# Kernel tuning notes

Measured on AMD Instinct MI355X. Metric: run time of the kernel, lower is better.

## Reference

```python
"""Hybrid interleaved decoder trunk: 4 layers, each = adaLN-modulated macaron block
  x += 0.5 * g1 * SwiGLU(mod(RMSNorm(x)))
  x +=       g2 * Mixer_i(mod(RMSNorm(x)))   Mixer_i = A (i even) / B (i odd)
  x += 0.5 * g3 * SwiGLU(mod(RMSNorm(x)))
A: causal sliding-window (128) grouped-query attention with learned per-head sinks,
   per-head QK RMSNorm and full-head-dim rotary, evaluated in banded 128-blocks.
B: short gated convolution y = W_out(B * conv3(C * v)), [B|C|v] = W_in x, causal depthwise width 3.
Inputs: x (BATCH, SEQ, D_MODEL) f32, c (BATCH, D_MODEL) f32, positions (BATCH, SEQ) int32, plus weights.
Output: (BATCH, SEQ, D_MODEL).
"""
import jax, jax.numpy as jnp
from jax import lax

D_MODEL = 1024
BATCH = 16
SEQ = 2048
DEPTH = 4

N_MIXERS = 2
N_HEADS = 16
N_KV_HEADS = 4
HEAD_DIM = D_MODEL // N_HEADS
GROUP = N_HEADS // N_KV_HEADS
QKV_DIM = (N_HEADS + 2 * N_KV_HEADS) * HEAD_DIM
WINDOW = 128
BLOCK = 128
ROPE_THETA = 10000.0
CONV_WIDTH = 3
D_FF = 2816
N_SUBLAYERS = 3
N_ADA = 3 * N_SUBLAYERS
EPS = 1e-6
N_ATTN_LAYERS = (DEPTH + 1) // 2
N_CONV_LAYERS = DEPTH // 2


def rms_norm(x, gain):
    xf = x.astype(jnp.float32)
    y = xf * lax.rsqrt(jnp.mean(xf * xf, axis=-1, keepdims=True) + EPS)
    return (y * gain.astype(jnp.float32)).astype(x.dtype)


def modulate(h, shift, scale):
    return h * (1.0 + scale[:, None, :]) + shift[:, None, :]


def swiglu(h, w_up, w_down):
    gate, up = jnp.split(h @ w_up, 2, axis=-1)
    return (jax.nn.silu(gate) * up) @ w_down


def rope_tables(positions, dtype):
    inv_freq = ROPE_THETA ** (-jnp.arange(0, HEAD_DIM, 2, dtype=jnp.float32) / HEAD_DIM)
    ang = positions.astype(jnp.float32)[..., None] * inv_freq
    return jnp.cos(ang)[:, :, None, :].astype(dtype), jnp.sin(ang)[:, :, None, :].astype(dtype)


def apply_rope(t, cos, sin):
    t1, t2 = jnp.split(t, 2, axis=-1)
    return jnp.concatenate([t1 * cos - t2 * sin, t2 * cos + t1 * sin], axis=-1)


def swa_sink_attention(h, cos, sin, w_qkv, b_qkv, q_gain, k_gain, sinks, w_o, b_o):
    b, s, _ = h.shape
    nb = s // BLOCK
    qkv = h @ w_qkv + b_qkv
    q, k, v = jnp.split(qkv, [N_HEADS * HEAD_DIM, (N_HEADS + N_KV_HEADS) * HEAD_DIM], axis=-1)
    q = q.reshape(b, s, N_HEADS, HEAD_DIM)
    k = k.reshape(b, s, N_KV_HEADS, HEAD_DIM)
    v = v.reshape(b, s, N_KV_HEADS, HEAD_DIM)
    q = apply_rope(rms_norm(q, q_gain), cos, sin)
    k = apply_rope(rms_norm(k, k_gain), cos, sin)
    qb = q.reshape(b, nb, BLOCK, N_KV_HEADS, GROUP, HEAD_DIM)

    def banded(t):
        tb = t.reshape(b, nb, BLOCK, N_KV_HEADS, HEAD_DIM)
        prev = jnp.pad(tb[:, :-1], ((0, 0), (1, 0), (0, 0), (0, 0), (0, 0)))
        return jnp.concatenate([prev, tb], axis=2)

    kb, vb = banded(k), banded(v)
    scores = jnp.einsum('bnqkgd,bnskd->bnkgqs', qb, kb,
                        preferred_element_type=jnp.float32) * (HEAD_DIM ** -0.5)
    blk = jnp.arange(nb)[:, None, None] * BLOCK
    q_pos = blk + jnp.arange(BLOCK)[None, :, None]
    k_pos = blk - BLOCK + jnp.arange(2 * BLOCK)[None, None, :]
    rel = q_pos - k_pos
    mask = (rel >= 0) & (rel < WINDOW) & (k_pos >= 0)
    scores = jnp.where(mask[None, :, None, None], scores, -jnp.inf)
    sink = jnp.broadcast_to(sinks.astype(jnp.float32).reshape(1, 1, N_KV_HEADS, GROUP, 1, 1),
                            scores.shape[:-1] + (1,))
    probs = jax.nn.softmax(jnp.concatenate([scores, sink], axis=-1), axis=-1)[..., :-1]
    out = jnp.einsum('bnkgqs,bnskd->bnqkgd', probs.astype(vb.dtype), vb)
    return out.reshape(b, s, N_HEADS * HEAD_DIM) @ w_o + b_o


def short_gated_conv(h, w_in, conv_w, w_out):
    gb, gc, v = jnp.split(h @ w_in, 3, axis=-1)
    u = gc * v
    conv = lax.conv_general_dilated(
        u, conv_w[:, None, :], window_strides=(1,), padding=[(CONV_WIDTH - 1, 0)],
        dimension_numbers=('NWC', 'WIO', 'NWC'), feature_group_count=D_MODEL)
    return (gb * conv) @ w_out


def setup_inputs(seed: int = 0) -> dict:
    key = jax.random.key(seed)
    ks = jax.random.split(key, 20)
    f32 = jnp.float32
    d = D_MODEL
    nrm = lambda k, shape, fan_in: jax.random.normal(k, shape, f32) * (fan_in ** -0.5)
    x = jax.random.normal(ks[0], (BATCH, SEQ, d), f32)
    c = jax.random.normal(ks[1], (BATCH, d), f32)
    positions = (jnp.arange(SEQ, dtype=jnp.int32)[None, :]
                 + jax.random.randint(ks[2], (BATCH, 1), 0, 4096, dtype=jnp.int32))
    norm_gain = 1.0 + 0.05 * jax.random.normal(ks[3], (DEPTH, N_SUBLAYERS, d), f32)
    w_ada = nrm(ks[4], (DEPTH, d, N_ADA * d), d)
    b_ada = 0.02 * jax.random.normal(ks[5], (DEPTH, N_ADA * d), f32)
    w_ffn_up = nrm(ks[6], (DEPTH, 2, d, 2 * D_FF), d)
    w_ffn_down = nrm(ks[7], (DEPTH, 2, D_FF, d), D_FF)
    attn_w_qkv = nrm(ks[8], (N_ATTN_LAYERS, d, QKV_DIM), d)
    attn_b_qkv = 0.02 * jax.random.normal(ks[9], (N_ATTN_LAYERS, QKV_DIM), f32)
    attn_q_gain = 1.0 + 0.05 * jax.random.normal(ks[10], (N_ATTN_LAYERS, HEAD_DIM), f32)
    attn_k_gain = 1.0 + 0.05 * jax.random.normal(ks[11], (N_ATTN_LAYERS, HEAD_DIM), f32)
    attn_sinks = 0.5 * jax.random.normal(ks[12], (N_ATTN_LAYERS, N_HEADS), f32)
    attn_w_o = nrm(ks[13], (N_ATTN_LAYERS, N_HEADS * HEAD_DIM, d), N_HEADS * HEAD_DIM)
    attn_b_o = 0.02 * jax.random.normal(ks[14], (N_ATTN_LAYERS, d), f32)
    conv_w_in = nrm(ks[15], (N_CONV_LAYERS, d, 3 * d), d)
    conv_w = nrm(ks[16], (N_CONV_LAYERS, CONV_WIDTH, d), CONV_WIDTH)
    conv_w_out = nrm(ks[17], (N_CONV_LAYERS, d, d), d)
    return {"x": x, "c": c, "positions": positions, "norm_gain": norm_gain,
            "w_ada": w_ada, "b_ada": b_ada, "w_ffn_up": w_ffn_up, "w_ffn_down": w_ffn_down,
            "attn_w_qkv": attn_w_qkv, "attn_b_qkv": attn_b_qkv, "attn_q_gain": attn_q_gain,
            "attn_k_gain": attn_k_gain, "attn_sinks": attn_sinks, "attn_w_o": attn_w_o,
            "attn_b_o": attn_b_o, "conv_w_in": conv_w_in, "conv_w": conv_w,
            "conv_w_out": conv_w_out}


def reference(x, c, positions, norm_gain, w_ada, b_ada, w_ffn_up, w_ffn_down,
              attn_w_qkv, attn_b_qkv, attn_q_gain, attn_k_gain, attn_sinks, attn_w_o,
              attn_b_o, conv_w_in, conv_w, conv_w_out):
    cos, sin = rope_tables(positions, x.dtype)
    c_act = jax.nn.silu(c)
    for i in range(DEPTH):
        mod = c_act @ w_ada[i] + b_ada[i]
        sh1, sc1, g1, sh2, sc2, g2, sh3, sc3, g3 = jnp.split(mod, N_ADA, axis=-1)
        h = modulate(rms_norm(x, norm_gain[i, 0]), sh1, sc1)
        x = x + 0.5 * g1[:, None, :] * swiglu(h, w_ffn_up[i, 0], w_ffn_down[i, 0])
        h = modulate(rms_norm(x, norm_gain[i, 1]), sh2, sc2)
        j = i // N_MIXERS
        if i % N_MIXERS == 0:
            y = swa_sink_attention(h, cos, sin, attn_w_qkv[j], attn_b_qkv[j], attn_q_gain[j],
                                   attn_k_gain[j], attn_sinks[j], attn_w_o[j], attn_b_o[j])
        else:
            y = short_gated_conv(h, conv_w_in[j], conv_w[j], conv_w_out[j])
        x = x + g2[:, None, :] * y
        h = modulate(rms_norm(x, norm_gain[i, 2]), sh3, sc3)
        x = x + 0.5 * g3[:, None, :] * swiglu(h, w_ffn_up[i, 1], w_ffn_down[i, 1])
    return x
```

## Files before the change

### kernel.hip

```cpp
#include <hip/hip_runtime.h>
#include <hip/hip_cooperative_groups.h>
#include <cstdio>
#include <cstdint>
namespace cg = cooperative_groups;
namespace pg8 {
#define PG8_LAS __attribute__((address_space(3)))
typedef unsigned short bf16_t;
typedef short bf16x8 __attribute__((ext_vector_type(8)));
typedef float f32x4 __attribute__((ext_vector_type(4)));
typedef unsigned u32x4 __attribute__((ext_vector_type(4)));
constexpr int BM = 256, BK = 64, HALF = 128, HTB = HALF * BK * 2  , STAGE_BYTES = 8 * HTB, NXCD = 8, WGM = 8;

__host__ __device__ __forceinline__ int lds_byte(int r, int c) { const int st = (r >> 4) * 2 + (c >> 5), rr = r & 15, cc = c & 31, ob = rr * 64 + cc * 2; return st * 1024 + (ob ^ (((ob >> 9) & 1) << 5)); }
__host__ __device__ __forceinline__ void stage_rc(int b, int& R, int& C) { const int st = b / 1024, sb = b % 1024, swz = sb ^ (((sb >> 9) & 1) << 5); R = (st >> 1) * 16 + swz / 64; C = (st & 1) * 32 + (swz % 64) / 2; }
__host__ __device__ __forceinline__ int perm32(int rho) { const int n = rho >> 4, i = rho & 15; return 8 * (i >> 2) + 4 * n + (i & 3); }

struct Unit { int pm, pn; };
struct Gemm { const bf16_t* A; const bf16_t* Bt; int M, N, K; };

struct StaticOrder {
    int nM, nN, nwg, G, c;
    __host__ __device__ void init(int M, int N, int G_, int c_) { nM = M / BM; nN = N / BM; nwg = nM * nN; G = G_; c = c_; }
    __host__ __device__ bool next(int i, Unit& u) const {
        const long L = (long)i * G + c; if (L >= nwg) return false;
// ... 9 lines not shown
typedef __bf16 bf16x2_t __attribute__((ext_vector_type(2)));
__device__ __forceinline__ unsigned cvt_pk_bf16(float lo, float hi) { const f32x2 v = {lo, hi}; const bf16x2_t b = __builtin_convertvector(v, bf16x2_t); return __builtin_bit_cast(unsigned, b); }
typedef unsigned u32x2 __attribute__((ext_vector_type(2)));
#define PG8_GAS __attribute__((address_space(1)))
__device__ __forceinline__ f32x4 ld4(const float* p) { return *(const PG8_GAS f32x4*)p; }
__device__ __forceinline__ u32x4 ld4u(const void* p) { return *(const PG8_GAS u32x4*)p; }
__device__ __forceinline__ void st4f(float* p, f32x4 v) { *(PG8_GAS f32x4*)p = v; }
__device__ __forceinline__ void st4u(void* p, u32x4 v) { *(PG8_GAS u32x4*)p = v; }
__device__ __forceinline__ u32x4 pack8(f32x4 a, f32x4 b) { u32x4 w; w.x = cvt_pk_bf16(a[0], a[1]); w.y = cvt_pk_bf16(a[2], a[3]); w.z = cvt_pk_bf16(b[0], b[1]); w.w = cvt_pk_bf16(b[2], b[3]); return w; }
__device__ __forceinline__ float silu_f(float g) { return g * __builtin_amdgcn_rcpf(1.f + __builtin_amdgcn_exp2f(-1.44269504f * g)); }
__device__ __forceinline__ float rstd_of(float ss, float inv_n) { return 1.0f / sqrtf(ss * inv_n + 1e-6f); }
__device__ __forceinline__ float rstd_row(const float* rsp, int row) {
    const f32x4 a = ld4(rsp + (size_t)row * 16), b = ld4(rsp + (size_t)row * 16 + 4), c = ld4(rsp + (size_t)row * 16 + 8), d = ld4(rsp + (size_t)row * 16 + 12);
    const float s = (((a[0] + a[1]) + (a[2] + a[3])) + ((b[0] + b[1]) + (b[2] + b[3]))) + (((c[0] + c[1]) + (c[2] + c[3])) + ((d[0] + d[1]) + (d[2] + d[3])));
    return rstd_of(s, 1.f / 1024.f);
}

__device__ __forceinline__ void rstd8(const float* rsp, int row0, int fq, float (&r)[2][4]) {
    f32x4 p[2][4];
#pragma unroll
    for (int ai = 0; ai < 2; ++ai)
#pragma unroll
        for (int m = 0; m < 4; ++m) p[ai][m] = ld4(rsp + (size_t)(row0 + ai * 128 + m * 16) * 16 + 4 * fq);
#pragma unroll
    for (int ai = 0; ai < 2; ++ai)
#pragma unroll
        for (int m = 0; m < 4; ++m) { float s = (p[ai][m][0] + p[ai][m][1]) + (p[ai][m][2] + p[ai][m][3]); s += __shfl_xor(s, 16); s += __shfl_xor(s, 32);
            r[ai][m] = __builtin_amdgcn_rsqf(s * (1.f / 1024.f) + 1e-6f); }
}

struct EpiUp {
    static constexpr bool PERM = true, AFTER_DRAIN = false;
    bf16_t* O; const float* rowss; const float* sb; PG8_LAS float* rl; mutable int last_pm;
    __device__ __forceinline__ void operator()(const f32x4 (&acc)[2][2][4][2], const Unit& u, int wr, int wc, int fr, int fq) const {
        const int b = u.pm >> 3;
        const float* sbp = sb + (size_t)b * 5632 + u.pn * 256 + wc * 32 + 8 * fq;
        f32x4 sg[2], su[2];
#pragma unroll
        for (int n = 0; n < 2; ++n) { sg[n] = ld4(sbp + 4 * n); su[n] = ld4(sbp + 128 + 4 * n); }
        const int row0 = u.pm * 256 + wr * 64 + fr;
        bf16_t* ob = O + u.pn * 128 + wc * 32 + 8 * fq;
        float rr[2][4];
        PG8_LAS float* rw = rl + (wr * 4 + wc) * 128 + fr;
        if (u.pm != last_pm) {
            rstd8(rowss, row0, fq, rr);
            if (fq == 0) {
#pragma unroll
                for (int ai = 0; ai < 2; ++ai)
#pragma unroll
                    for (int m = 0; m < 4; ++m) rw[(ai * 4 + m) * 16] = rr[ai][m]; }
            last_pm = u.pm;
        } else {
#pragma unroll
            for (int ai = 0; ai < 2; ++ai)
#pragma unroll
                for (int m = 0; m < 4; ++m) rr[ai][m] = rw[(ai * 4 + m) * 16];
        }
#pragma unroll
        for (int ai = 0; ai < 2; ++ai)
#pragma unroll
            for (int m = 0; m < 4; ++m) {
                const int row = row0 + ai * 128 + m * 16; const float r = rr[ai][m]; const f32x2 r2 = {r, r};
                u32x4 w;
#pragma unroll
                for (int n = 0; n < 2; ++n) { const f32x4 ga = acc[ai][0][m][n], ua = acc[ai][1][m][n];
#pragma unroll
                    for (int h = 0; h < 2; ++h) {
                        const f32x2 g2 = (f32x2){ga[2 * h], ga[2 * h + 1]} * r2 + (f32x2){sg[n][2 * h], sg[n][2 * h + 1]};
                        const f32x2 u2 = (f32x2){ua[2 * h], ua[2 * h + 1]} * r2 + (f32x2){su[n][2 * h], su[n][2 * h + 1]};
                        const f32x2 t2 = g2 * (-1.44269504f);
                        f32x2 d2; d2.x = __builtin_amdgcn_exp2f(t2.x); d2.y = __builtin_amdgcn_exp2f(t2.y); d2 = d2 + 1.0f;
                        f32x2 q2; q2.x = __builtin_amdgcn_rcpf(d2.x); q2.y = __builtin_amdgcn_rcpf(d2.y);
                        const f32x2 a2 = (g2 * u2) * q2;
                        w[2 * n + h] = cvt_pk_bf16(a2.x, a2.y); } }
                st4u(ob + (size_t)row * 2816, w);
            }
    }
};

__device__ __forceinline__ f32x4 bf4_lo(u32x4 w) { f32x4 r; r[0] = __builtin_bit_cast(float, w[0] << 16); r[1] = __builtin_bit_cast(float, w[0] & 0xffff0000u); r[2] = __builtin_bit_cast(float, w[1] << 16); r[3] = __builtin_bit_cast(float, w[1] & 0xffff0000u); return r; }
__device__ __forceinline__ f32x4 bf4_hi(u32x4 w) { f32x4 r; r[0] = __builtin_bit_cast(float, w[2] << 16); r[1] = __builtin_bit_cast(float, w[2] & 0xffff0000u); r[2] = __builtin_bit_cast(float, w[3] << 16); r[3] = __builtin_bit_cast(float, w[3] & 0xffff0000u); return r; }
struct EpiResid {
    static constexpr bool PERM = true, AFTER_DRAIN = false;
    const void* base; void* out; int base_f32, out_f32; const float* gate; const float* bias;
    bf16_t* AP; const float* Gn; float* nrowss;
    __device__ __forceinline__ void operator()(const f32x4 (&acc)[2][2][4][2], const Unit& u, int wr, int wc, int fr, int fq) const {
        const int b = u.pm >> 3;
        const int col0 = u.pn * 256 + wc * 32 + 8 * fq;
        f32x4 gt[2][2], bs[2][2], G[2][2];
#pragma unroll
        for (int bj = 0; bj < 2; ++bj)
#pragma unroll
            for (int n = 0; n < 2; ++n) { const int c = col0 + 128 * bj + 4 * n;
                gt[bj][n] = ld4(gate + b * 1024 + c);
                bs[bj][n] = bias ? ld4(bias + c) : (f32x4){0.f, 0.f, 0.f, 0.f};
                G[bj][n] = AP ? ld4(Gn + b * 1024 + c) : (f32x4){0.f, 0.f, 0.f, 0.f}; }
        const int row0 = u.pm * 256 + wr * 64 + fr;
#pragma unroll
        for (int ai = 0; ai < 2; ++ai)
#pragma unroll
            for (int m = 0; m < 4; ++m) {
                const int row = row0 + ai * 128 + m * 16; const size_t off = (size_t)row * 1024 + col0; float ss = 0.f;
#pragma unroll
                for (int bj = 0; bj < 2; ++bj) { f32x4 xin[2], xn[2];
                    if (base_f32) { xin[0] = ld4((const float*)base + off + 128 * bj); xin[1] = ld4((const float*)base + off + 128 * bj + 4); }
                    else { const u32x4 w = ld4u((const bf16_t*)base + off + 128 * bj); xin[0] = bf4_lo(w); xin[1] = bf4_hi(w); }
#pragma unroll
                    for (int n = 0; n < 2; ++n) { xn[n] = xin[n] + gt[bj][n] * (acc[ai][bj][m][n] + bs[bj][n]);
                        ss += (xn[n][0] * xn[n][0] + xn[n][1] * xn[n][1]) + (xn[n][2] * xn[n][2] + xn[n][3] * xn[n][3]); }
                    if (out_f32) { st4f((float*)out + off + 128 * bj, xn[0]); st4f((float*)out + off + 128 * bj + 4, xn[1]); }
                    else st4u((bf16_t*)out + off + 128 * bj, pack8(xn[0], xn[1]));
                    if (AP) st4u(AP + off + 128 * bj, pack8(xn[0] * G[bj][0], xn[1] * G[bj][1])); }
                if (AP) { ss += __shfl_xor(ss, 16); ss += __shfl_xor(ss, 32); if (fq == 0) *(PG8_GAS float*)(nrowss + (size_t)row * 16 + u.pn * 4 + wc) = ss; }
                if (m & 1) asm volatile("" ::: "memory");
            }
    }
};

struct EpiQKV {
    static constexpr bool PERM = true, AFTER_DRAIN = false;
    bf16_t *Q, *K, *V; const float* rowss; const float* sb; const float* qg; const float* kg; const float* cosT; const float* sinT;
    __device__ __forceinline__ void operator()(const f32x4 (&acc)[2][2][4][2], const Unit& u, int wr, int wc, int fr, int fq) const {
        const int b = u.pm >> 3;
        const float* sbp = sb + (size_t)b * 1536 + u.pn * 256 + wc * 32 + 8 * fq;
        f32x4 sv[2][2], gv[2][2];
        const int typ = u.pn < 4 ? 0 : (u.pn == 4 ? 1 : 2);
        const float* gp = (typ == 0 ? qg : kg) + 8 * fq;
#pragma unroll
        for (int bj = 0; bj < 2; ++bj)
#pragma unroll
            for (int n = 0; n < 2; ++n) { sv[bj][n] = ld4(sbp + 128 * bj + 4 * n); gv[bj][n] = ld4(gp + 32 * bj + 4 * n); }
        const int row0 = u.pm * 256 + wr * 64 + fr;
        float rr[2][4]; rstd8(rowss, row0, fq, rr);
        bf16_t* dst; int pitch; float osc = 1.f;
        if (typ == 0) { dst = Q + (u.pn * 4 + wc) * 64 + 8 * fq; pitch = 1024; osc = 0.125f * 1.44269504f; }
        else if (typ == 1) { dst = K + wc * 64 + 8 * fq; pitch = 256; }
        else { dst = V + wc * 64 + 8 * fq; pitch = 256; }
#pragma unroll
        for (int ai = 0; ai < 2; ++ai)
#pragma unroll
            for (int m = 0; m < 4; ++m) {
                const int row = row0 + ai * 128 + m * 16; const float r = rr[ai][m];
                f32x4 v[2][2]; float ss = 0.f;
#pragma unroll
                for (int bj = 0; bj < 2; ++bj)
#pragma unroll
                    for (int n = 0; n < 2; ++n) { v[bj][n] = acc[ai][bj][m][n] * r + sv[bj][n];
                        ss += (v[bj][n][0] * v[bj][n][0] + v[bj][n][1] * v[bj][n][1]) + (v[bj][n][2] * v[bj][n][2] + v[bj][n][3] * v[bj][n][3]); }
                bf16_t* dp = dst + (size_t)row * pitch;
                if (typ == 2) {
                    st4u(dp, pack8(v[0][0], v[0][1])); st4u(dp + 32, pack8(v[1][0], v[1][1]));
                } else {
                    ss += __shfl_xor(ss, 16); ss += __shfl_xor(ss, 32);
                    const float rn = rstd_of(ss, 1.f / 64.f) * osc;
                    f32x4 o1[2], o2[2];
#pragma unroll
                    for (int n = 0; n < 2; ++n) { const f32x4 cs = ld4(cosT + (size_t)row * 32 + 8 * fq + 4 * n), sn = ld4(sinT + (size_t)row * 32 + 8 * fq + 4 * n);
                        const f32x4 y1 = v[0][n] * gv[0][n] * rn, y2 = v[1][n] * gv[1][n] * rn;
                        o1[n] = y1 * cs - y2 * sn; o2[n] = y2 * cs + y1 * sn; }
                    st4u(dp, pack8(o1[0], o1[1])); st4u(dp + 32, pack8(o2[0], o2[1]));
                }
            }
    }
};

struct EpiCin {
    static constexpr bool PERM = true, AFTER_DRAIN = false;
    bf16_t *U, *GB; const float* rowss; const float* sb;
    __device__ __forceinline__ void operator()(const f32x4 (&acc)[2][2][4][2], const Unit& u, int wr, int wc, int fr, int fq) const {
        const int b = u.pm >> 3;
        const float* sbp = sb + (size_t)b * 3072 + u.pn * 256 + wc * 32 + 8 * fq;
        f32x4 sv[2][2];
#pragma unroll
        for (int bj = 0; bj < 2; ++bj)
#pragma unroll
            for (int n = 0; n < 2; ++n) sv[bj][n] = ld4(sbp + 128 * bj + 4 * n);
        const int row0 = u.pm * 256 + wr * 64 + fr;
        float rr[2][4]; rstd8(rowss, row0, fq, rr);
        const bool isu = u.pn < 8;
        bf16_t* ob = isu ? U + u.pn * 128 + wc * 32 + 8 * fq : GB + (u.pn - 8) * 256 + wc * 32 + 8 * fq;
#pragma unroll
        for (int ai = 0; ai < 2; ++ai)
#pragma unroll
            for (int m = 0; m < 4; ++m) {
                const int row = row0 + ai * 128 + m * 16; const float r = rr[ai][m];
                f32x4 v[2][2];
#pragma unroll
                for (int bj = 0; bj < 2; ++bj)
#pragma unroll
                    for (int n = 0; n < 2; ++n) v[bj][n] = acc[ai][bj][m][n] * r + sv[bj][n];
                bf16_t* dp = ob + (size_t)row * 1024;
                if (isu) { st4u(dp, pack8(v[0][0] * v[1][0], v[0][1] * v[1][1])); }
                else { st4u(dp, pack8(v[0][0], v[0][1])); st4u(dp + 128, pack8(v[1][0], v[1][1])); }
            }
    }
};

// ... 273 lines not shown
    r -= IT_QKV;
    if (r < IT_O) { const int i = r / 512; r -= i * 512; transpose_item((const float*)a.in[13] + (size_t)i * 1024 * 1024, 1024, 1024, (bf16_t*)(ws + WS_O) + (size_t)i * 1024 * 1024, 0, scr, r, lane); return; }
    r -= IT_O;
    if (r < IT_CIN) { const int i = r / 1536; r -= i * 1536; transpose_item((const float*)a.in[15] + (size_t)i * 1024 * NCIN, 1024, NCIN, (bf16_t*)(ws + WS_CIN) + (size_t)i * NCIN * 1024, 3, scr, r, lane); return; }
    r -= IT_CIN;
    { const int i = r / 512; r -= i * 512; transpose_item((const float*)a.in[17] + (size_t)i * 1024 * 1024, 1024, 1024, (bf16_t*)(ws + WS_COUT) + (size_t)i * 1024 * 1024, 0, scr, r, lane); }
}

constexpr int GEMV_TASKS = DEPTH * (NADA / 256);
__device__ __forceinline__ void gemv_task(const Args& a, int task, LAS unsigned char* lds, int tid, int lane, int wid) {
    const float* c = (const float*)a.in[1]; const float* w_ada = (const float*)a.in[4]; const float* b_ada = (const float*)a.in[5];
    float* mod = (float*)(a.ws + WS_MOD);
    LAS float* cact = (LAS float*)lds;
    LAS float* red = (LAS float*)(lds + 65536);
    const int l = task / 36, n0 = (task % 36) * 256;
    __syncthreads();
    { int t0 = tid; asm volatile("" : "+v"(t0));
#pragma unroll 4
      for (int i = 0; i < 32; ++i) { const int idx = t0 + 512 * i, k = idx >> 4, b = idx & 15; const float v = c[b * 1024 + k]; cact[idx] = v / (1.f + __expf(-v)); } }
    __syncthreads();
    float acc[64];
#pragma unroll
    for (int i = 0; i < 64; ++i) acc[i] = 0.f;
    const float* wp = w_ada + ((size_t)l * 1024 + wid * 128) * NADA + n0 + 4 * lane;
#pragma unroll 1
    for (int kb = 0; kb < 128; kb += 8) {
        f32x4 wv[8];
#pragma unroll
        for (int u = 0; u < 8; ++u) wv[u] = *(const f32x4*)(wp + (size_t)(kb + u) * NADA);
#pragma unroll
        for (int u = 0; u < 8; ++u) {
            const LAS f32x4* cp = (const LAS f32x4*)(cact + (wid * 128 + kb + u) * 16);
#pragma unroll
            for (int bq = 0; bq < 4; ++bq) { const f32x4 cb = cp[bq];
#pragma unroll
                for (int e = 0; e < 4; ++e)
#pragma unroll
                    for (int j = 0; j < 4; ++j) acc[(bq * 4 + e) * 4 + j] += cb[e] * wv[u][j]; }
            asm volatile("" ::: "memory");
        }
    }
#pragma unroll
    for (int r = 0; r < 2; ++r) {
#pragma unroll
        for (int q = 0; q < 32; ++q) red[(wid * 32 + q) * 64 + lane] = acc[32 * r + q];
        __syncthreads();
#pragma unroll
        for (int i = 0; i < 4; ++i) { const int idx = tid + 512 * i, q = idx >> 6, ln = idx & 63; float s = 0.f;
#pragma unroll
            for (int w = 0; w < 8; ++w) s += red[(w * 32 + q) * 64 + ln];
            const int A = 32 * r + q, bb = A >> 2, j = A & 3;
            mod[((size_t)l * 16 + bb) * NADA + n0 + 4 * ln + j] = s + b_ada[l * NADA + n0 + 4 * ln + j]; }
        __syncthreads();
    }
}

__device__ __forceinline__ void sincos_acc(float angf, float& co, float& si) {
    const double a = (double)angf;
    const double qd = __builtin_rint(a * 0.63661977236758134308);
    const double r = __builtin_fma(-qd, 1.57079632679489661923, a), r2 = r * r;
    double sp = 1.0 / 6227020800.0; sp = sp * r2 - 1.0 / 39916800.0; sp = sp * r2 + 1.0 / 362880.0; sp = sp * r2 - 1.0 / 5040.0; sp = sp * r2 + 1.0 / 120.0; sp = sp * r2 - 1.0 / 6.0; sp = sp * r2 + 1.0; sp = sp * r;
    double cp = 1.0 / 479001600.0; cp = cp * r2 - 1.0 / 3628800.0; cp = cp * r2 + 1.0 / 40320.0; cp = cp * r2 - 1.0 / 720.0; cp = cp * r2 + 1.0 / 24.0; cp = cp * r2 - 0.5; cp = cp * r2 + 1.0;
    const int q = ((int)qd) & 3;
    const double s = (q == 0) ? sp : (q == 1) ? cp : (q == 2) ? -sp : -cp;
    const double cc = (q == 0) ? cp : (q == 1) ? -sp : (q == 2) ? -cp : sp;
    co = (float)cc; si = (float)s;
}

__device__ __forceinline__ void p0a(const Args& a, LAS unsigned char* lds, int tid, int lane, int wid) {
    const int G = gridDim.x, bx = blockIdx.x;
    int ngemv = G < GEMV_TASKS ? G : GEMV_TASKS;
    constexpr int XSPLIT = 3840;
    if (bx < ngemv) { for (int t = bx; t < GEMV_TASKS; t += ngemv) gemv_task(a, t, lds, tid, lane, wid); __syncthreads(); }
    LAS float* scr = (LAS float*)(lds + wid * 16384);
    int xs = 0;
    if (G > ngemv) { xs = XSPLIT; if (bx >= ngemv) { const int nw = (G - ngemv) * NWAVES; for (int it = (bx - ngemv) * NWAVES + wid; it < xs; it += nw) conv_item(a, it, scr, lane); } }
    { const int nw = G * NWAVES; for (int it = xs + bx * NWAVES + wid; it < NITEMS; it += nw) conv_item(a, it, scr, lane); }
    if (bx == 0) { unsigned* bw = (unsigned*)(a.ws + WS_BARW); for (int i = tid; i < XCD_BAR_WORDS; i += NTHREADS) bw[i] = 0u; }
    const int gt = bx * NTHREADS + tid, nt = G * NTHREADS;
    const int* pos = (const int*)a.in[2]; float* cosT = (float*)(a.ws + WS_COS); float* sinT = (float*)(a.ws + WS_SIN);
    for (int idx = gt; idx < MROWS * 32; idx += nt) { const int row = idx >> 5, p = idx & 31; const float ang = (float)pos[row] * INVF[p]; float co, si; sincos_acc(ang, co, si); cosT[idx] = co; sinT[idx] = si; }
}

constexpr int SB_TASKS = (8 * NUP + 2 * NQKV + 2 * NCIN) / 16;
__device__ __forceinline__ void sb_task(const Args& a, int task, int lane) {
    int s = 0, r = task, N = NUP;
    for (s = 0; s < 12; ++s) { const int l = s / 3, j = s % 3; N = (j != 1) ? NUP : ((l & 1) ? NCIN : NQKV); if (r < N / 16) break; r -= N / 16; }
    const int l = s / 3, j = s % 3;
    const bf16_t* Bt;
    if (j == 0) Bt = (const bf16_t*)(a.ws + WS_UP) + (size_t)(2 * l) * NUP * 1024;
    else if (j == 2) Bt = (const bf16_t*)(a.ws + WS_UP) + (size_t)(2 * l + 1) * NUP * 1024;
    else if (l & 1) Bt = (const bf16_t*)(a.ws + WS_CIN) + (size_t)(l >> 1) * NCIN * 1024;
    else Bt = (const bf16_t*)(a.ws + WS_QKV) + (size_t)(l >> 1) * NQKV * 1024;
    const float* shift = (const float*)(a.ws + WS_MOD) + (size_t)l * 16 * NADA + 3 * j * 1024;
    float* sb = (float*)(a.ws + WS_SB) + (size_t)s * SB_STRIDE;
    const int n0 = 16 * r, i16 = lane & 15, kq = lane >> 4;
    const bf16_t* bp = Bt + (size_t)(n0 + i16) * 1024 + 8 * kq;
    const float* sp = shift + (size_t)i16 * NADA + 8 * kq;
    f32x4 c = {0.f, 0.f, 0.f, 0.f};
#pragma unroll 8
    for (int kk = 0; kk < 32; ++kk) {
        const bf16x8 wb = *(const bf16x8*)(bp + 32 * kk);
        const f32x4 s0 = *(const f32x4*)(sp + 32 * kk), s1 = *(const f32x4*)(sp + 32 * kk + 4);
        u32x4 w; w.x = pk2(s0[0], s0[1]); w.y = pk2(s0[2], s0[3]); w.z = pk2(s1[0], s1[1]); w.w = pk2(s1[2], s1[3]);
        c = __builtin_amdgcn_mfma_f32_16x16x32_bf16(wb, __builtin_bit_cast(bf16x8, w), c, 0, 0, 0);
    }
    const int n = n0 + 4 * kq;
    if (j == 1 && !(l & 1)) { const int pn = n >> 8, q = (n >> 5) & 7, src = 256 * pn + 64 * (q & 3) + 32 * (q >> 2) + (n & 31);
        const f32x4 bv = *(const f32x4*)((const float*)a.in[9] + (size_t)(l >> 1) * NQKV + src); c = c + bv; }
    *(f32x4*)(sb + (size_t)i16 * N + n) = c;
}
__device__ __forceinline__ void p0b(const Args& a, int tid, int lane, int wid) {
    const int gw = blockIdx.x * NWAVES + wid, NGW = gridDim.x * NWAVES;
    for (int t = gw; t < SB_TASKS; t += NGW) sb_task(a, t, lane);
    const float* x = (const float*)a.in[0]; const float* gain = (const float*)a.in[3]; const float* mod = (const float*)(a.ws + WS_MOD);
    { float* par = (float*)(a.ws + WS_PAR);
      for (int idx = blockIdx.x * NTHREADS + tid; idx < PAR_N; idx += gridDim.x * NTHREADS) { float v;
          if (idx < PAR_QG) v = ((const float*)a.in[14])[idx]; else if (idx < PAR_KG) v = ((const float*)a.in[10])[idx - PAR_QG]; else if (idx < PAR_SINK) v = ((const float*)a.in[11])[idx - PAR_KG];
          else if (idx < PAR_CW) v = ((const float*)a.in[12])[idx - PAR_SINK]; else v = ((const float*)a.in[16])[idx - PAR_CW];
          par[idx] = v; } }
    { float* GT = (float*)(a.ws + WS_GT); float* GATE = (float*)(a.ws + WS_GATE);
      for (int idx = blockIdx.x * NTHREADS + tid; idx < 12 * 16 * 1024; idx += gridDim.x * NTHREADS) { const int s = idx >> 14, b = (idx >> 10) & 15, k = idx & 1023, l = s / 3, j = s % 3;
          const float* m = mod + ((size_t)l * 16 + b) * NADA + 3 * j * 1024; GT[idx] = gain[s * 1024 + k] * (1.0f + m[1024 + k]); GATE[idx] = (j == 1 ? 1.0f : 0.5f) * m[2048 + k]; } }
    bf16_t* AP = (bf16_t*)(a.ws + WS_AP); float* rs = (float*)(a.ws + WS_RS);
    for (int row0 = gw; row0 < MROWS; row0 += 4 * NGW) {
        f32x4 v[4][4];
#pragma unroll
        for (int q = 0; q < 4; ++q) { const int row = row0 + q * NGW; if (row < MROWS) { const float* xr = x + (size_t)row * 1024 + 4 * lane;
#pragma unroll
                for (int j = 0; j < 4; ++j) v[q][j] = *(const f32x4*)(xr + 256 * j); } }
#pragma unroll
        for (int q = 0; q < 4; ++q) { const int row = row0 + q * NGW; if (row < MROWS) {
            const int b = row >> 11; const float* sc = mod + (size_t)b * NADA + 1024 + 4 * lane; float ss = 0.f;
#pragma unroll
            for (int j = 0; j < 4; ++j) ss += (v[q][j][0] * v[q][j][0] + v[q][j][1] * v[q][j][1]) + (v[q][j][2] * v[q][j][2] + v[q][j][3] * v[q][j][3]);
            ss = wave_sum(ss);
            if (lane < 4) *(f32x4*)(rs + (size_t)row * 16 + 4 * lane) = (f32x4){lane == 0 ? ss : 0.f, 0.f, 0.f, 0.f};
#pragma unroll
            for (int j = 0; j < 4; ++j) { const f32x4 g = *(const f32x4*)(gain + 4 * lane + 256 * j) * (*(const f32x4*)(sc + 256 * j) + 1.0f); const f32x4 o = v[q][j] * g;
                u32x2 w; w.x = pk2(o[0], o[1]); w.y = pk2(o[2], o[3]); *(u32x2*)(AP + (size_t)row * 1024 + 4 * lane + 256 * j) = w; } } }
    }
}

constexpr int ATT_KS = 144, ATT_VS = 260, ATT_VOFF = 256 * ATT_KS;
__device__ __forceinline__ void attn_phase(LAS unsigned char* lds, const bf16_t* Q, const bf16_t* K, const bf16_t* V, bf16_t* O, const float* sinks, int tid, int lane, int wid, int u_first, int u_end, int u_step) {
    const int q32 = lane & 31, hi = lane >> 5;
    const float NEG = -__builtin_inff();
    for (int unit = u_first; unit < u_end; unit += u_step) {
        const int qb = unit & 15, kvh = (unit >> 4) & 3, b = unit >> 6;
        const size_t rowbase = (size_t)b * SEQ; const int kstart = (qb - 1) * 128;
        __syncthreads();
#pragma unroll
        for (int i = 0; i < 4; ++i) { const int idx = tid + 512 * i, row = idx >> 3, ch = idx & 7, kr = kstart + row;
            u32x4 kv = {0u, 0u, 0u, 0u}, vv = {0u, 0u, 0u, 0u};
            if (kr >= 0) { kv = *(const u32x4*)(K + (rowbase + kr) * 256 + kvh * 64 + ch * 8); vv = *(const u32x4*)(V + (rowbase + kr) * 256 + kvh * 64 + ch * 8); }
            *(LAS u32x4*)(lds + row * ATT_KS + ch * 16) = kv;
            LAS bf16_t* vt = (LAS bf16_t*)(lds + ATT_VOFF) + (ch * 8) * ATT_VS + row;
#pragma unroll
            for (int e = 0; e < 8; ++e) vt[e * ATT_VS] = (bf16_t)((vv[e >> 1] >> (16 * (e & 1))) & 0xffffu);
        }
        __syncthreads();
        const int head = kvh * 4 + (wid >> 1), h2 = wid & 1;
        const float sink2 = sinks[head] * 1.44269504f;
#pragma unroll 1
        for (int qi = 0; qi < 2; ++qi) {
            const int qo = 64 * h2 + 32 * qi, kt0 = qo >> 5;
            const size_t qrow = rowbase + qb * 128 + qo + q32;
            bf16x8 qr[4];
#pragma unroll
            for (int ks = 0; ks < 4; ++ks) qr[ks] = *(const bf16x8*)(Q + qrow * 1024 + head * 64 + ks * 16 + hi * 8);
            f32x16 s[5];
#pragma unroll
            for (int j = 0; j < 5; ++j) {
                const int kt = kt0 + j;
                f32x16 acc = {0.f, 0.f, 0.f, 0.f, 0.f, 0.f, 0.f, 0.f, 0.f, 0.f, 0.f, 0.f, 0.f, 0.f, 0.f, 0.f};
#pragma unroll
                for (int ks = 0; ks < 4; ++ks) { const bf16x8 ka = *(const LAS bf16x8*)(lds + (32 * kt + q32) * ATT_KS + ks * 32 + hi * 16);
                    acc = __builtin_amdgcn_mfma_f32_32x32x16_bf16(ka, qr[ks], acc, 0, 0, 0); }
                const bool dead = (qb == 0) && (kt < 4);
#pragma unroll
                for (int r = 0; r < 16; ++r) { const int key = (r & 3) + 8 * (r >> 2) + 4 * hi;
                    bool ok = !dead;
                    if (j == 0) ok = ok && (q32 < key);
                    if (j == 4) ok = ok && (key <= q32);
                    acc[r] = ok ? acc[r] : NEG; }
                s[j] = acc;
            }
            float mx = sink2;
#pragma unroll
            for (int j = 0; j < 5; ++j)
#pragma unroll
                for (int r = 0; r < 16; ++r) mx = fmaxf(mx, s[j][r]);
            mx = fmaxf(mx, __shfl_xor(mx, 32));
            float l = 0.f;
#pragma unroll
            for (int j = 0; j < 5; ++j)
#pragma unroll
                for (int r = 0; r < 16; ++r) { const float p = __builtin_amdgcn_exp2f(s[j][r] - mx); s[j][r] = p; l += p; }
            l += __shfl_xor(l, 32);
            l += __builtin_amdgcn_exp2f(sink2 - mx);
            f32x16 o[2];
#pragma unroll
            for (int db = 0; db < 2; ++db) o[db] = (f32x16){0.f, 0.f, 0.f, 0.f, 0.f, 0.f, 0.f, 0.f, 0.f, 0.f, 0.f, 0.f, 0.f, 0.f, 0.f, 0.f};
#pragma unroll
            for (int j = 0; j < 5; ++j) {
                const int kt = kt0 + j;
#pragma unroll
                for (int st = 0; st < 2; ++st) {
                    u32x4 pw; pw.x = pg8::cvt_pk_bf16(s[j][8 * st + 0], s[j][8 * st + 1]); pw.y = pg8::cvt_pk_bf16(s[j][8 * st + 2], s[j][8 * st + 3]);
                    pw.z = pg8::cvt_pk_bf16(s[j][8 * st + 4], s[j][8 * st + 5]); pw.w = pg8::cvt_pk_bf16(s[j][8 * st + 6], s[j][8 * st + 7]);
                    const bf16x8 pb = __builtin_bit_cast(bf16x8, pw);
#pragma unroll
                    for (int db = 0; db < 2; ++db) {
                        const LAS unsigned char* vp = lds + ATT_VOFF + ((q32 + 32 * db) * ATT_VS + 32 * kt + 16 * st + 4 * hi) * 2;
                        const s16x4 lo = *(const LAS s16x4*)(vp), hh = *(const LAS s16x4*)(vp + 16);
                        const bf16x8 va = {lo[0], lo[1], lo[2], lo[3], hh[0], hh[1], hh[2], hh[3]};
                        o[db] = __builtin_amdgcn_mfma_f32_32x32x16_bf16(va, pb, o[db], 0, 0, 0);
                    }
                }
            }
            const float inv = 1.0f / l;
            bf16_t* op = O + qrow * 1024 + head * 64 + 4 * hi;
// ... 54 lines not shown
    __syncthreads();
    cg::this_grid().sync();
    __builtin_amdgcn_fence(__ATOMIC_ACQUIRE, "agent");
    asm volatile("s_waitcnt vmcnt(0)" ::: "memory");
}
#ifndef MK_MULTI
#define MK_MULTI 0
#endif
#ifndef LAYER_STEPS
#define LAYER_STEPS {0, 1, 2, 3, 4, 5, 6}
#endif
__device__ const int LSTEP[] = LAYER_STEPS;
constexpr int NLS = sizeof(LSTEP) / sizeof(int);
#ifndef REP_PRO
#define REP_PRO 1
#endif
#ifndef REP_P0B
#define REP_P0B 1
#endif
__global__ void __launch_bounds__(NTHREADS, 2) mk_fwd(Args a) {
    extern __shared__ __attribute__((aligned(16))) unsigned char lds_raw[];
    LAS unsigned char* lds = (LAS unsigned char*)lds_raw;
    unsigned char* ws = a.ws;
    volatile LAS unsigned* bst = (volatile LAS unsigned*)(lds + 131072 + 512);
    if (threadIdx.x == 0) { bst[0] = 0u; bst[1] = 0u; }
    __syncthreads();
    {
        int tid = threadIdx.x; asm volatile("" : "+v"(tid)); const int lane = tid & 63, wid = __builtin_amdgcn_readfirstlane(tid >> 6);
#ifndef NO_P0A
        for (int rep = 0; rep < REP_PRO; ++rep) { p0a(a, lds, tid, lane, wid); __syncthreads(); }
#endif
        grid_seam();
    }
    if (threadIdx.x == 0) bst[2] = xb_add((unsigned*)(ws + WS_BARW) + XB_XCNT(xb_xcc_id()), 1u);
#define XBAR() do { XcdBarrier xb_; xb_.bar = (unsigned*)(ws + WS_BARW); xb_.x = xb_xcc_id(); xb_.st = bst; xcd_barrier(xb_); } while (0)
    {
        int tid = threadIdx.x; asm volatile("" : "+v"(tid)); const int lane = tid & 63, wid = __builtin_amdgcn_readfirstlane(tid >> 6);
#ifndef NO_P0B
        for (int rep = 0; rep < REP_P0B; ++rep) p0b(a, tid, lane, wid);
#endif
        XBAR();
    }
    if (threadIdx.x == 0) { unsigned* bw = (unsigned*)(ws + WS_BARW); bool reg = (gridDim.x == 256u);
        for (unsigned j = 0; j < 8; ++j) reg = reg && (xb_ld(&bw[XB_XCNT(j)]) == 32u);
#ifdef FORCE_GLOBAL
        reg = false;
#endif
        const unsigned x = xb_xcc_id();
        bst[3] = reg ? 1u : 0u; bst[4] = reg ? bst[2] * 8u + x : (unsigned)blockIdx.x; bst[5] = x; }
    __syncthreads();
    const float* xin = (const float*)a.in[0]; float* const outp = a.out;
    for (int it = 0; it < DEPTH * NLS; ++it) {
        unsigned char* ws = a.ws; asm volatile("" : "+s"(ws));
#define SLAB_EL ((size_t)12 * MiB)
#define TBASE(off_el, pitch, flat_el) (BST(3) ? BIG + (size_t)BST(5) * SLAB_EL + (size_t)(off_el) - (size_t)BST(5) * 4096 * (pitch) : BIG + (size_t)(flat_el))
#define T_ACT TBASE(0, DFF, 0)
#define T_Q   TBASE(0, 1024, 0)
#define T_K   TBASE(4 * MiB, 256, 32 * MiB)
#define T_V   TBASE(5 * MiB, 256, 40 * MiB)
#define T_ATT TBASE(6 * MiB, 1024, 48 * MiB)
#define T_U   TBASE(0, 1024, 0)
#define T_GB  TBASE(4 * MiB, 1024, (size_t)MROWS * 1024)
#define T_A2  TBASE(8 * MiB, 1024, (size_t)2 * MROWS * 1024)
#define BST(i) __builtin_amdgcn_readfirstlane((int)bst[i])
        float* rs = (float*)(ws + WS_RS); const float* sbt = (const float*)(ws + WS_SB);
        bf16_t* AP = (bf16_t*)(ws + WS_AP); bf16_t* BIG = (bf16_t*)(ws + WS_BIG);
        const float* GT = (const float*)(ws + WS_GT); const float* GATE = (const float*)(ws + WS_GATE);
        const float* par = (const float*)(ws + WS_PAR);
        int tid = threadIdx.x; asm volatile("" : "+v"(tid));
        const int lane = tid & 63, wid = __builtin_amdgcn_readfirstlane(tid >> 6);
        {
            const int l = it / NLS, k = LSTEP[it % NLS], s0 = 3 * l, jx = l >> 1;
            if (k == 0 || k == 5) {
                const int i = (k == 5), s = s0 + 2 * i;
                pg8::Gemm g{AP, (const bf16_t*)(ws + WS_UP) + (size_t)(2 * l + i) * NUP * 1024, MROWS, NUP, 1024};
                pg8::StaticOrder S; S.init(MROWS, NUP, gridDim.x, BST(4));
                pg8::EpiUp E{T_ACT, rs, sbt + (size_t)s * SB_STRIDE, (LAS float*)(lds + 131072 + 1024), -1};
                #ifndef NO_UP
                pg8::gemm_phase<pg8::EpiUp, pg8::StaticOrder, true, true>(lds, g, S, E, tid);
#endif
            } else if (k == 1 || k == 6 || k == 4) {
                pg8::Gemm g; pg8::EpiResid E;
                const int ridx = 3 * l + (k == 1 ? 0 : (k == 4 ? 1 : 2));
                bf16_t* const xs0 = (bf16_t*)(ws + WS_XALT); bf16_t* const xs1 = xs0 + (size_t)MROWS * 1024;
                E.out_f32 = (ridx == 3 * DEPTH - 1); E.base_f32 = (ridx == 0);
                E.out = E.out_f32 ? (void*)outp : (void*)((ridx & 1) ? xs1 : xs0); E.base = E.base_f32 ? (const void*)xin : (const void*)((ridx & 1) ? xs0 : xs1); E.AP = AP; E.bias = nullptr;
                if (k == 4) {
                    g = pg8::Gemm{(l & 1) ? T_A2 : T_ATT, (l & 1) ? (const bf16_t*)(ws + WS_COUT) + (size_t)jx * 1024 * 1024 : (const bf16_t*)(ws + WS_O) + (size_t)jx * 1024 * 1024, MROWS, 1024, 1024};
                    E.gate = GATE + (s0 + 1) * 16384; if (!(l & 1)) E.bias = par + PAR_BO + jx * 1024;
                    E.Gn = GT + (s0 + 2) * 16384; E.nrowss = rs;
                } else {
                    const int i = (k == 6);
                    g = pg8::Gemm{T_ACT, (const bf16_t*)(ws + WS_DN) + (size_t)(2 * l + i) * 1024 * DFF, MROWS, 1024, DFF};
                    E.gate = GATE + (s0 + 2 * i) * 16384;
                    if (!i) { E.Gn = GT + (s0 + 1) * 16384; E.nrowss = rs; }
                    else if (l < DEPTH - 1) { E.Gn = GT + (s0 + 3) * 16384; E.nrowss = rs; }
                    else { E.AP = nullptr; E.Gn = GT; E.nrowss = rs; }
                }
                pg8::StaticOrder S; S.init(MROWS, 1024, gridDim.x, BST(4));
                #ifndef NO_RES
                pg8::gemm_phase<pg8::EpiResid, pg8::StaticOrder, true, true>(lds, g, S, E, tid);
#endif
            } else if (k == 2) {
                if (!(l & 1)) {
                    pg8::Gemm g{AP, (const bf16_t*)(ws + WS_QKV) + (size_t)jx * NQKV * 1024, MROWS, NQKV, 1024};
                    pg8::StaticOrder S; S.init(MROWS, NQKV, gridDim.x, BST(4));
                    pg8::EpiQKV E{T_Q, T_K, T_V, rs, sbt + (size_t)(s0 + 1) * SB_STRIDE,
                                  par + PAR_QG + jx * 64, par + PAR_KG + jx * 64, (const float*)(ws + WS_COS), (const float*)(ws + WS_SIN)};
                    #ifndef NO_QKV
                    pg8::gemm_phase<pg8::EpiQKV, pg8::StaticOrder, true, true>(lds, g, S, E, tid);
#endif
                } else {
                    pg8::Gemm g{AP, (const bf16_t*)(ws + WS_CIN) + (size_t)jx * NCIN * 1024, MROWS, NCIN, 1024};
                    pg8::StaticOrder S; S.init(MROWS, NCIN, gridDim.x, BST(4));
                    pg8::EpiCin E{T_U, T_GB, rs, sbt + (size_t)(s0 + 1) * SB_STRIDE};
                    #ifndef NO_CIN
                    pg8::gemm_phase<pg8::EpiCin, pg8::StaticOrder, true, true>(lds, g, S, E, tid);
#endif
                }
            } else {
#ifndef NO_ATT
                if (!(l & 1)) attn_phase(lds, T_Q, T_K, T_V, T_ATT, par + PAR_SINK + jx * 16, tid, lane, wid, BST(3) ? BST(5) * 128 + (BST(4) >> 3) : (int)blockIdx.x, BST(3) ? BST(5) * 128 + 128 : NBATCH * 64, BST(3) ? 32 : (int)gridDim.x);
                else
#endif
#ifndef NO_CONV
                conv_phase(T_U, T_GB, T_A2, par + PAR_CW + jx * 3 * 1024, tid, BST(3) ? BST(5) * 64 + (BST(4) >> 3) : (int)blockIdx.x, BST(3) ? BST(5) * 64 + 64 : MROWS / 64, BST(3) ? 32 : (int)gridDim.x);
#endif
                ;
            }
        }
        if (it + 1 < DEPTH * NLS) { unsigned char* ws = a.ws; asm volatile("" : "+s"(ws));
            if (__builtin_amdgcn_readfirstlane((int)bst[3])) xcc_barrier((unsigned*)(ws + WS_BARW), (unsigned)__builtin_amdgcn_readfirstlane((int)bst[5]), 32u); else XBAR();
#ifdef DOUBLE_SEAM
            XBAR(); XBAR();
#endif
        }
    }
}

extern "C" void kernel_launch(void* const* d_in, const int* in_sizes, int n_in, void* d_out, int out_size, void* d_ws, size_t ws_size, hipStream_t stream) {
    static int grid = 0;
    if (grid == 0) {
        if (n_in != 18 || out_size != MROWS * DM || ws_size < WS_END) { fprintf(stderr, "kernel_launch: unexpected problem (n_in %d, out %d, ws %zu); nothing launched\n", n_in, out_size, ws_size); grid = -1; return; }
        int dev = 0, cus = 0, per_cu = 0;
        if (hipGetDevice(&dev) != hipSuccess || hipDeviceGetAttribute(&cus, hipDeviceAttributeMultiprocessorCount, dev) != hipSuccess) { grid = -1; return; }
        if (hipFuncSetAttribute((const void*)mk_fwd, hipFuncAttributeMaxDynamicSharedMemorySize, LDS_BYTES) != hipSuccess) { fprintf(stderr, "kernel_launch: hipFuncSetAttribute failed\n"); grid = -1; return; }
        if (hipOccupancyMaxActiveBlocksPerMultiprocessor(&per_cu, (const void*)mk_fwd, NTHREADS, LDS_BYTES) != hipSuccess || per_cu < 1) { fprintf(stderr, "kernel_launch: occupancy query says %d\n", per_cu); per_cu = 1; }
        (void)hipGetLastError();
        grid = cus * per_cu;
    }
    if (grid < 0) return;
    Args a{};
    for (int i = 0; i < 18; ++i) a.in[i] = d_in[i];
    a.out = (float*)d_out; a.ws = (unsigned char*)d_ws;
#if MK_MULTI
    for (int ph = 0; ph < NPH; ++ph) { a.ph_lo = ph; a.ph_hi = ph + 1; hipLaunchKernelGGL(mk_fwd, dim3(grid), dim3(NTHREADS), LDS_BYTES, stream, a); }
#else
    a.ph_lo = 0; a.ph_hi = NPH;
    void* args[] = {&a};
    hipError_t e = hipLaunchCooperativeKernel((const void*)mk_fwd, dim3(grid), dim3(NTHREADS), args, LDS_BYTES, stream);
    if (e != hipSuccess) fprintf(stderr, "cooperative launch failed: %s (grid %d)\n", hipGetErrorString(e), grid);
#endif
}
```

Measured before the change: 5.633 ms.

## Reconstruct residual from normalized activations instead of storing separate residual stream

The residual epilogue no longer reads and writes a separate bf16/f32 residual copy. It recovers x by reading the gain-scaled normalized activation buffer AP and multiplying by a precomputed reciprocal gain table. Only the final sublayer writes f32 output. This removes one full activation read and one write per residual GEMM, and the AP buffer is read and then overwritten in place. The risks are a precision loss, because the residual now travels as bf16 x*g and is divided back, plus a clamp for near-zero gains, and possible read/write hazards across tiles that share AP.

```diff
diff --git a/kernel.hip b/kernel.hip
--- a/kernel.hip
+++ b/kernel.hip
@@ -115,19 +115,19 @@
 __device__ __forceinline__ f32x4 bf4_hi(u32x4 w) { f32x4 r; r[0] = __builtin_bit_cast(float, w[2] << 16); r[1] = __builtin_bit_cast(float, w[2] & 0xffff0000u); r[2] = __builtin_bit_cast(float, w[3] << 16); r[3] = __builtin_bit_cast(float, w[3] & 0xffff0000u); return r; }
 struct EpiResid {
     static constexpr bool PERM = true, AFTER_DRAIN = false;
-    const void* base; void* out; int base_f32, out_f32; const float* gate; const float* bias;
-    bf16_t* AP; const float* Gn; float* nrowss;
+    const bf16_t* AP_in; float* out; const float* gate; const float* bias;
+    bf16_t* AP; const float* Gn; const float* RGp; float* nrowss;
     __device__ __forceinline__ void operator()(const f32x4 (&acc)[2][2][4][2], const Unit& u, int wr, int wc, int fr, int fq) const {
         const int b = u.pm >> 3;
         const int col0 = u.pn * 256 + wc * 32 + 8 * fq;
-        f32x4 gt[2][2], bs[2][2], G[2][2];
+        f32x4 gt[2][2], G[2][2], rg[2][2];
 #pragma unroll
         for (int bj = 0; bj < 2; ++bj)
 #pragma unroll
             for (int n = 0; n < 2; ++n) { const int c = col0 + 128 * bj + 4 * n;
                 gt[bj][n] = ld4(gate + b * 1024 + c);
-                bs[bj][n] = bias ? ld4(bias + c) : (f32x4){0.f, 0.f, 0.f, 0.f};
-                G[bj][n] = AP ? ld4(Gn + b * 1024 + c) : (f32x4){0.f, 0.f, 0.f, 0.f}; }
+                G[bj][n] = AP ? ld4(Gn + b * 1024 + c) : (f32x4){0.f, 0.f, 0.f, 0.f};
+                rg[bj][n] = ld4(RGp + b * 1024 + c); }
         const int row0 = u.pm * 256 + wr * 64 + fr;
 #pragma unroll
         for (int ai = 0; ai < 2; ++ai)
@@ -136,16 +136,14 @@
                 const int row = row0 + ai * 128 + m * 16; const size_t off = (size_t)row * 1024 + col0; float ss = 0.f;
 #pragma unroll
                 for (int bj = 0; bj < 2; ++bj) { f32x4 xin[2], xn[2];
-                    if (base_f32) { xin[0] = ld4((const float*)base + off + 128 * bj); xin[1] = ld4((const float*)base + off + 128 * bj + 4); }
-                    else { const u32x4 w = ld4u((const bf16_t*)base + off + 128 * bj); xin[0] = bf4_lo(w); xin[1] = bf4_hi(w); }
-#pragma unroll
-                    for (int n = 0; n < 2; ++n) { xn[n] = xin[n] + gt[bj][n] * (acc[ai][bj][m][n] + bs[bj][n]);
+                    { const u32x4 w = ld4u(AP_in + off + 128 * bj); xin[0] = bf4_lo(w) * rg[bj][0]; xin[1] = bf4_hi(w) * rg[bj][1]; }
+#pragma unroll
+                    for (int n = 0; n < 2; ++n) { f32x4 y = acc[ai][bj][m][n]; if (bias) y = y + ld4(bias + col0 + 128 * bj + 4 * n); xn[n] = xin[n] + gt[bj][n] * y;
                         ss += (xn[n][0] * xn[n][0] + xn[n][1] * xn[n][1]) + (xn[n][2] * xn[n][2] + xn[n][3] * xn[n][3]); }
-                    if (out_f32) { st4f((float*)out + off + 128 * bj, xn[0]); st4f((float*)out + off + 128 * bj + 4, xn[1]); }
-                    else st4u((bf16_t*)out + off + 128 * bj, pack8(xn[0], xn[1]));
+                    if (out) { st4f(out + off + 128 * bj, xn[0]); st4f(out + off + 128 * bj + 4, xn[1]); }
                     if (AP) st4u(AP + off + 128 * bj, pack8(xn[0] * G[bj][0], xn[1] * G[bj][1])); }
                 if (AP) { ss += __shfl_xor(ss, 16); ss += __shfl_xor(ss, 32); if (fq == 0) *(PG8_GAS float*)(nrowss + (size_t)row * 16 + u.pn * 4 + wc) = ss; }
-                if (m & 1) asm volatile("" ::: "memory");
+                asm volatile("" ::: "memory");
             }
     }
 };
@@ -585,6 +583,7 @@
     for (int idx = gt; idx < MROWS * 32; idx += nt) { const int row = idx >> 5, p = idx & 31; const float ang = (float)pos[row] * INVF[p]; float co, si; sincos_acc(ang, co, si); cosT[idx] = co; sinT[idx] = si; }
 }
 
+__device__ __forceinline__ float gclamp(float g) { return fabsf(g) < 1e-20f ? copysignf(1e-20f, g) : g; }
 constexpr int SB_TASKS = (8 * NUP + 2 * NQKV + 2 * NCIN) / 16;
 __device__ __forceinline__ void sb_task(const Args& a, int task, int lane) {
     int s = 0, r = task, N = NUP;
@@ -624,7 +623,7 @@
           par[idx] = v; } }
     { float* GT = (float*)(a.ws + WS_GT); float* GATE = (float*)(a.ws + WS_GATE);
       for (int idx = blockIdx.x * NTHREADS + tid; idx < 12 * 16 * 1024; idx += gridDim.x * NTHREADS) { const int s = idx >> 14, b = (idx >> 10) & 15, k = idx & 1023, l = s / 3, j = s % 3;
-          const float* m = mod + ((size_t)l * 16 + b) * NADA + 3 * j * 1024; GT[idx] = gain[s * 1024 + k] * (1.0f + m[1024 + k]); GATE[idx] = (j == 1 ? 1.0f : 0.5f) * m[2048 + k]; } }
+          const float* m = mod + ((size_t)l * 16 + b) * NADA + 3 * j * 1024; { const float g_ = gclamp(gain[s * 1024 + k] * (1.0f + m[1024 + k])); GT[idx] = g_; ((float*)(a.ws + WS_XALT))[idx] = 1.0f / g_; } GATE[idx] = (j == 1 ? 1.0f : 0.5f) * m[2048 + k]; } }
     bf16_t* AP = (bf16_t*)(a.ws + WS_AP); float* rs = (float*)(a.ws + WS_RS);
     for (int row0 = gw; row0 < MROWS; row0 += 4 * NGW) {
         f32x4 v[4][4];
@@ -640,7 +639,7 @@
             ss = wave_sum(ss);
             if (lane < 4) *(f32x4*)(rs + (size_t)row * 16 + 4 * lane) = (f32x4){lane == 0 ? ss : 0.f, 0.f, 0.f, 0.f};
 #pragma unroll
-            for (int j = 0; j < 4; ++j) { const f32x4 g = *(const f32x4*)(gain + 4 * lane + 256 * j) * (*(const f32x4*)(sc + 256 * j) + 1.0f); const f32x4 o = v[q][j] * g;
+            for (int j = 0; j < 4; ++j) { f32x4 g = *(const f32x4*)(gain + 4 * lane + 256 * j) * (*(const f32x4*)(sc + 256 * j) + 1.0f); g[0] = gclamp(g[0]); g[1] = gclamp(g[1]); g[2] = gclamp(g[2]); g[3] = gclamp(g[3]); const f32x4 o = v[q][j] * g;
                 u32x2 w; w.x = pk2(o[0], o[1]); w.y = pk2(o[2], o[3]); *(u32x2*)(AP + (size_t)row * 1024 + 4 * lane + 256 * j) = w; } } }
     }
 }
@@ -861,9 +860,8 @@
             } else if (k == 1 || k == 6 || k == 4) {
                 pg8::Gemm g; pg8::EpiResid E;
                 const int ridx = 3 * l + (k == 1 ? 0 : (k == 4 ? 1 : 2));
-                bf16_t* const xs0 = (bf16_t*)(ws + WS_XALT); bf16_t* const xs1 = xs0 + (size_t)MROWS * 1024;
-                E.out_f32 = (ridx == 3 * DEPTH - 1); E.base_f32 = (ridx == 0);
-                E.out = E.out_f32 ? (void*)outp : (void*)((ridx & 1) ? xs1 : xs0); E.base = E.base_f32 ? (const void*)xin : (const void*)((ridx & 1) ? xs0 : xs1); E.AP = AP; E.bias = nullptr;
+                E.out = (ridx == 3 * DEPTH - 1) ? outp : nullptr;
+                E.AP_in = AP; E.RGp = (const float*)(ws + WS_XALT) + (size_t)ridx * 16384; E.AP = AP; E.bias = nullptr;
                 if (k == 4) {
                     g = pg8::Gemm{(l & 1) ? T_A2 : T_ATT, (l & 1) ? (const bf16_t*)(ws + WS_COUT) + (size_t)jx * 1024 * 1024 : (const bf16_t*)(ws + WS_O) + (size_t)jx * 1024 * 1024, MROWS, 1024, 1024};
                     E.gate = GATE + (s0 + 1) * 16384; if (!(l & 1)) E.bias = par + PAR_BO + jx * 1024;
```

Result: faster. 5.399 ms (-4.1%).
